# Optimization experiments

Measured on AMD Instinct MI355X. Metric: run time of the kernel, lower is better.

## Reference

```python
"""Hybrid bidirectional encoder layer: parallel differential-attention and bidirectional HGRN2 branches
merged by per-channel sigmoid gates, followed by a squared-ReLU MLP, with sandwich RMSNorm.

Inputs:  x_prompt (BATCH, SEQ, D_MODEL), x_sample (DEC_BATCH, DEC_SEQ, D_MODEL), shared weights.
Outputs: (y_prompt (BATCH, SEQ, D_MODEL), y_sample (DEC_BATCH, DEC_SEQ, D_MODEL)).
"""
import math
import jax, jax.numpy as jnp
from jax import lax
import numpy as np

D_MODEL = 1024
BATCH = 4
SEQ = 4096
DEPTH = 1
DEC_BATCH = 8
DEC_SEQ = 8192

A_HEADS = 8
A_HEAD_DIM = 64
A_VALUE_DIM = 2 * A_HEAD_DIM
A_QK = A_HEADS * 2 * A_HEAD_DIM
A_WIDTH = A_HEADS * A_VALUE_DIM
Q_BLOCK = 128
NUM_BUCKETS = 32
MAX_DISTANCE = 128
G_HEADS = 8
G_KEY_DIM = 128
G_VALUE_DIM = 128
G_KWIDTH = G_HEADS * G_KEY_DIM
G_VWIDTH = G_HEADS * G_VALUE_DIM
CHUNK = 64
D_FF = 4 * D_MODEL
EPS = 1e-6

IN_SPLITS = (A_QK, A_QK, A_WIDTH, G_KWIDTH, G_KWIDTH, G_KWIDTH, G_VWIDTH, G_VWIDTH, D_MODEL, D_MODEL)
IN_WIDTH = sum(IN_SPLITS)
SPLIT_IDX = tuple(int(s) for s in np.cumsum(IN_SPLITS)[:-1])


def rmsnorm(x, g):
    xf = x.astype(jnp.float32)
    y = xf * lax.rsqrt(jnp.mean(xf * xf, axis=-1, keepdims=True) + EPS)
    return (y * g.astype(jnp.float32)).astype(x.dtype)


def t5_bucket(rel):
    nb = NUM_BUCKETS // 2
    ret = (rel > 0).astype(jnp.int32) * nb
    n = jnp.abs(rel)
    max_exact = nb // 2
    is_small = n < max_exact
    nf = jnp.maximum(n, 1).astype(jnp.float32)
    large = max_exact + (jnp.log(nf / max_exact) / math.log(MAX_DISTANCE / max_exact)
                         * (nb - max_exact)).astype(jnp.int32)
    large = jnp.minimum(large, nb - 1)
    return ret + jnp.where(is_small, n, large)


def diff_attention(q, k, v, rel_bias, lam, lam_init, g_sub):
    B, T = q.shape[0], q.shape[1]
    nblk = T // Q_BLOCK
    scale = A_HEAD_DIM ** -0.5
    kpos = jnp.arange(T, dtype=jnp.int32)
    qb = q.reshape(B, nblk, Q_BLOCK, A_HEADS, 2, A_HEAD_DIM).transpose(1, 0, 2, 3, 4, 5)
    starts = jnp.arange(nblk, dtype=jnp.int32) * Q_BLOCK

    def block(args):
        qblk, start = args
        s = jnp.einsum('bqhcd,bkhcd->bhcqk', qblk, k).astype(jnp.float32) * scale
        qpos = start + jnp.arange(Q_BLOCK, dtype=jnp.int32)
        bucket = t5_bucket(kpos[None, :] - qpos[:, None])
        bias = jnp.transpose(rel_bias[bucket].astype(jnp.float32), (2, 0, 1))
        p = jax.nn.softmax(s + bias[None, :, None], axis=-1)
        w = p[:, :, 0] - lam * p[:, :, 1]
        return jnp.einsum('bhqk,bkhv->bqhv', w.astype(v.dtype), v)

    o = lax.map(block, (qb, starts))
    o = o.transpose(1, 0, 2, 3, 4).reshape(B, T, A_HEADS, A_VALUE_DIM)
    o = rmsnorm(o, g_sub) * (1.0 - lam_init)
    return o.reshape(B, T, A_WIDTH)


def gla_chunk_scan(q, k, v, g):
    B, H, T, dk = q.shape
    dv = v.shape[-1]
    n = T // CHUNK

    def chunks(a):
        return jnp.moveaxis(a.reshape(B, H, n, CHUNK, a.shape[-1]), 2, 0)

    mask = jnp.tril(jnp.ones((CHUNK, CHUNK), dtype=bool))[..., None]

    def step(S, inp):
        qc, kc, vc, gc = inp
        b = jnp.cumsum(gc, axis=-2)
        diff = b[..., :, None, :] - b[..., None, :, :]
        decay = jnp.where(mask, jnp.exp(jnp.where(mask, diff, 0.0)), 0.0)
        A = jnp.einsum('bhtk,bhsk,bhtsk->bhts', qc, kc, decay)
        o = (jnp.einsum('bhtk,bhkv->bhtv', qc * jnp.exp(b), S)
             + jnp.einsum('bhts,bhsv->bhtv', A, vc))
        bl = b[..., -1:, :]
        S = (jnp.exp(bl)[..., 0, :, None] * S
             + jnp.einsum('bhsk,bhsv->bhkv', kc * jnp.exp(bl - b), vc))
        return S, o

    S0 = jnp.zeros((B, H, dk, dv), jnp.float32)
    _, o = lax.scan(step, S0, (chunks(q), chunks(k), chunks(v), chunks(g)))
    return jnp.moveaxis(o, 0, 2).reshape(B, H, T, dv)


def hgrn2_bidir(q, zf_fwd, zf_bwd, i, og, lb_f, lb_b, g_out):
    B, T = q.shape[0], q.shape[1]

    def heads(a, d):
        return a.astype(jnp.float32).reshape(B, T, G_HEADS, d).transpose(0, 2, 1, 3)

    qh = heads(q, G_KEY_DIM)
    vh = heads(i, G_VALUE_DIM)

    def direction(zf, lb, flip):
        f = lb + (1.0 - lb) * jax.nn.sigmoid(zf.astype(jnp.float32))
        kh = heads(1.0 - f, G_KEY_DIM)
        gh = heads(jnp.log(f), G_KEY_DIM)
        if flip:
            o = gla_chunk_scan(jnp.flip(qh, 2), jnp.flip(kh, 2), jnp.flip(vh, 2), jnp.flip(gh, 2))
            return jnp.flip(o, 2)
        return gla_chunk_scan(qh, kh, vh, gh)

    o = direction(zf_fwd, lb_f, False) + direction(zf_bwd, lb_b, True)
    o = o.transpose(0, 2, 1, 3)
    gate = jax.nn.silu(og.astype(jnp.float32)).reshape(B, T, G_HEADS, G_VALUE_DIM)
    o = rmsnorm(o, g_out) * gate
    return o.reshape(B, T, G_VWIDTH).astype(q.dtype)


def encoder_layer(x, l, rel_bias, g_mix_pre, w_in, lam_q1, lam_k1, lam_q2, lam_k2, g_attn_sub,
                  lb_fwd, lb_bwd, g_hgrn_out, w_proj_a, w_proj_b, w_out, g_mix_post,
                  g_mlp_pre, w_mlp_up, w_mlp_down, g_mlp_post):
    B, T = x.shape[0], x.shape[1]
    h = rmsnorm(x, g_mix_pre[l])
    proj = h @ w_in[l]
    aq, ak, av, gq, gff, gfb, gi, gog, ga, gb = jnp.split(proj, SPLIT_IDX, axis=-1)

    lam_init = 0.8 - 0.6 * math.exp(-0.3 * l)
    lam = (jnp.exp(jnp.sum(lam_q1[l].astype(jnp.float32) * lam_k1[l].astype(jnp.float32)))
           - jnp.exp(jnp.sum(lam_q2[l].astype(jnp.float32) * lam_k2[l].astype(jnp.float32)))
           + lam_init)
    o_a = diff_attention(aq.reshape(B, T, A_HEADS, 2, A_HEAD_DIM),
                         ak.reshape(B, T, A_HEADS, 2, A_HEAD_DIM),
                         av.reshape(B, T, A_HEADS, A_VALUE_DIM),
                         rel_bias, lam, lam_init, g_attn_sub[l])

    lb_f = jnp.cumsum(jax.nn.softmax(lb_fwd.astype(jnp.float32), axis=0), axis=0)[l]
    lb_b = jnp.cumsum(jax.nn.softmax(lb_bwd.astype(jnp.float32), axis=0), axis=0)[l]
    o_b = hgrn2_bidir(gq, gff, gfb, gi, gog, lb_f, lb_b, g_hgrn_out[l])

    merged = jax.nn.sigmoid(ga) * (o_a @ w_proj_a[l]) + jax.nn.sigmoid(gb) * (o_b @ w_proj_b[l])
    x = x + rmsnorm(merged @ w_out[l], g_mix_post[l])

    h = rmsnorm(x, g_mlp_pre[l])
    u = jnp.square(jax.nn.relu(h @ w_mlp_up[l]))
    return x + rmsnorm(u @ w_mlp_down[l], g_mlp_post[l])


def setup_inputs(seed: int = 0) -> dict:
    key = jax.random.key(seed)
    ks = jax.random.split(key, 24)
    nrm = jax.random.normal

    def gain(k, d):
        return 1.0 + 0.05 * nrm(k, (DEPTH, d), jnp.float32)

    return {
        'x_prompt': nrm(ks[0], (BATCH, SEQ, D_MODEL), jnp.float32),
        'x_sample': nrm(ks[1], (DEC_BATCH, DEC_SEQ, D_MODEL), jnp.float32),
        'rel_bias': 0.5 * nrm(ks[2], (NUM_BUCKETS, A_HEADS), jnp.float32),
        'g_mix_pre': gain(ks[3], D_MODEL),
        'w_in': nrm(ks[4], (DEPTH, D_MODEL, IN_WIDTH), jnp.float32) * D_MODEL ** -0.5,
        'lam_q1': 0.1 * nrm(ks[5], (DEPTH, A_HEAD_DIM), jnp.float32),
        'lam_k1': 0.1 * nrm(ks[6], (DEPTH, A_HEAD_DIM), jnp.float32),
        'lam_q2': 0.1 * nrm(ks[7], (DEPTH, A_HEAD_DIM), jnp.float32),
        'lam_k2': 0.1 * nrm(ks[8], (DEPTH, A_HEAD_DIM), jnp.float32),
        'g_attn_sub': gain(ks[9], A_VALUE_DIM),
        'lb_fwd': 0.5 * nrm(ks[10], (DEPTH + 1, G_KWIDTH), jnp.float32),
        'lb_bwd': 0.5 * nrm(ks[11], (DEPTH + 1, G_KWIDTH), jnp.float32),
        'g_hgrn_out': gain(ks[12], G_VALUE_DIM),
        'w_proj_a': nrm(ks[13], (DEPTH, A_WIDTH, D_MODEL), jnp.float32) * A_WIDTH ** -0.5,
        'w_proj_b': nrm(ks[14], (DEPTH, G_VWIDTH, D_MODEL), jnp.float32) * G_VWIDTH ** -0.5,
        'w_out': nrm(ks[15], (DEPTH, D_MODEL, D_MODEL), jnp.float32) * D_MODEL ** -0.5,
        'g_mix_post': gain(ks[16], D_MODEL),
        'g_mlp_pre': gain(ks[17], D_MODEL),
        'w_mlp_up': nrm(ks[18], (DEPTH, D_MODEL, D_FF), jnp.float32) * D_MODEL ** -0.5,
        'w_mlp_down': nrm(ks[19], (DEPTH, D_FF, D_MODEL), jnp.float32) * D_FF ** -0.5,
        'g_mlp_post': gain(ks[20], D_MODEL),
    }


def reference(x_prompt, x_sample, rel_bias, g_mix_pre, w_in, lam_q1, lam_k1, lam_q2, lam_k2,
              g_attn_sub, lb_fwd, lb_bwd, g_hgrn_out, w_proj_a, w_proj_b, w_out, g_mix_post,
              g_mlp_pre, w_mlp_up, w_mlp_down, g_mlp_post):
    def trunk(x):
        for l in range(DEPTH):
            x = encoder_layer(x, l, rel_bias, g_mix_pre, w_in, lam_q1, lam_k1, lam_q2, lam_k2,
                              g_attn_sub, lb_fwd, lb_bwd, g_hgrn_out, w_proj_a, w_proj_b, w_out,
                              g_mix_post, g_mlp_pre, w_mlp_up, w_mlp_down, g_mlp_post)
        return x

    y_prompt = trunk(x_prompt)
    y_sample = trunk(x_sample)
    return (y_prompt, y_sample)
```

## Files before the change

kernel.hip:

```cpp
#include <hip/hip_runtime.h>
#include <hip/hip_cooperative_groups.h>
#include <cstdio>
#include <cstdint>
namespace cg = cooperative_groups;

#ifndef N_LAUNCH_MODE
#define N_LAUNCH_MODE 1
#endif

#define LAS __attribute__((address_space(3)))
typedef unsigned short bf16_t;
typedef short bf16x8 __attribute__((ext_vector_type(8)));
typedef float f32x4 __attribute__((ext_vector_type(4)));
typedef float f32x16 __attribute__((ext_vector_type(16)));
typedef unsigned u32x4 __attribute__((ext_vector_type(4)));
typedef unsigned u32x2 __attribute__((ext_vector_type(2)));
typedef float f32x2_t __attribute__((ext_vector_type(2)));
typedef __bf16 bf16x2_t __attribute__((ext_vector_type(2)));

constexpr int D = 1024, NPROJ = 10240, FF = 4096;
constexpr int MR = 16384;
constexpr int NROUND = 5;
constexpr float EPS = 1e-6f;
constexpr float LOG2E = 1.4426950408889634f;
// ... 195 lines not shown
#undef PG8_LDB
#undef PG8_MMA
#undef PG8_WAIT_V
#undef PG8_WAIT_L
#undef PG8_BAR
#undef PG8_SCHED
}
}

struct Params {
    const float* in[21];
    float* out;
    unsigned char* ws;
    int ph_lo, ph_hi;
};
enum { I_XP = 0, I_XS, I_RELB, I_GPRE, I_WIN, I_LQ1, I_LK1, I_LQ2, I_LK2, I_GSUB, I_LBF, I_LBB, I_GHO, I_WPA, I_WPB, I_WOUT, I_GPOST, I_GMPRE, I_WUP, I_WDN, I_GMPOST };

constexpr int LDS_BYTES = 151552;

__device__ __forceinline__ float wave_sum(float v) {
#pragma unroll
    for (int o = 1; o < 64; o <<= 1) v += __shfl_xor(v, o);
    return v;
}
__device__ __forceinline__ float half_sum(float v) {
#pragma unroll
    for (int o = 1; o < 32; o <<= 1) v += __shfl_xor(v, o);
    return v;
}

__device__ __forceinline__ void p0_transpose_item(const float* W, int K, int N, bf16_t* WT, LAS float* scr, int item, int lane, bool scale_q) {
    const int nblk = N / 32, kb = item / nblk, nb = item % nblk, k0 = 64 * kb, n0 = 32 * nb;
    const float sc = (scale_q && n0 < 1024) ? QSCALE : 1.f;
#pragma unroll 8
    for (int i = 0; i < 32; ++i) { const int kk = 2 * i + (lane >> 5); scr[kk * 33 + (lane & 31)] = W[(size_t)(k0 + kk) * N + n0 + (lane & 31)] * sc; }
    asm volatile("s_waitcnt lgkmcnt(0)" ::: "memory");
    const int c = lane & 7;
#pragma unroll
    for (int j = 0; j < 4; ++j) { const int n = (lane >> 3) + 8 * j; const LAS float* s = scr + (8 * c) * 33 + n;
        u32x4 o; o.x = cvtpk(s[0 * 33], s[1 * 33]); o.y = cvtpk(s[2 * 33], s[3 * 33]); o.z = cvtpk(s[4 * 33], s[5 * 33]); o.w = cvtpk(s[6 * 33], s[7 * 33]);
        *(u32x4*)(WT + (size_t)(n0 + n) * K + k0 + 8 * c) = o; }
    asm volatile("s_waitcnt lgkmcnt(0)" ::: "memory");
}

__device__ __forceinline__ void row_prenorm(const float* xrow, const float* g, bf16_t* orow, int lane) {
    f32x4 v[4]; float s = 0.f;
#pragma unroll
    for (int j = 0; j < 4; ++j) { v[j] = *(const f32x4*)(xrow + 4 * lane + 256 * j); s += (v[j].x * v[j].x + v[j].y * v[j].y) + (v[j].z * v[j].z + v[j].w * v[j].w); }
    const float r = 1.f / sqrtf(wave_sum(s) * (1.f / D) + EPS);
#pragma unroll
    for (int j = 0; j < 4; ++j) { const f32x4 gg = *(const f32x4*)(g + 4 * lane + 256 * j);
        u32x2 w; w.x = cvtpk(v[j].x * r * gg.x, v[j].y * r * gg.y); w.y = cvtpk(v[j].z * r * gg.z, v[j].w * r * gg.w);
        *(u32x2*)(orow + 4 * lane + 256 * j) = w; }
}
__device__ __forceinline__ void row_normres1(const float* xrow, const bf16_t* yrow, const float* g1, const float* g2, float* outrow, bf16_t* hrow, int lane) {
    f32x4 y[4]; float s = 0.f;
#pragma unroll
    for (int j = 0; j < 4; ++j) { const u32x2 w = *(const u32x2*)(yrow + 4 * lane + 256 * j);
        y[j] = (f32x4){bf2f(w.x & 0xffffu), bf2f(w.x >> 16), bf2f(w.y & 0xffffu), bf2f(w.y >> 16)};
        s += (y[j].x * y[j].x + y[j].y * y[j].y) + (y[j].z * y[j].z + y[j].w * y[j].w); }
    const float r = 1.f / sqrtf(wave_sum(s) * (1.f / D) + EPS);
    float s2 = 0.f;
#pragma unroll
    for (int j = 0; j < 4; ++j) { const f32x4 xx = *(const f32x4*)(xrow + 4 * lane + 256 * j); const f32x4 gg = *(const f32x4*)(g1 + 4 * lane + 256 * j);
        y[j] = xx + y[j] * r * gg; *(f32x4*)(outrow + 4 * lane + 256 * j) = y[j];
        s2 += (y[j].x * y[j].x + y[j].y * y[j].y) + (y[j].z * y[j].z + y[j].w * y[j].w); }
    const float r2 = 1.f / sqrtf(wave_sum(s2) * (1.f / D) + EPS);
#pragma unroll
    for (int j = 0; j < 4; ++j) { const f32x4 gg = *(const f32x4*)(g2 + 4 * lane + 256 * j);
        u32x2 w; w.x = cvtpk(y[j].x * r2 * gg.x, y[j].y * r2 * gg.y); w.y = cvtpk(y[j].z * r2 * gg.z, y[j].w * r2 * gg.w);
        *(u32x2*)(hrow + 4 * lane + 256 * j) = w; }
}
__device__ __forceinline__ void row_final(const bf16_t* yrow, const float* g, float* outrow, int lane) {
    f32x4 y[4]; float s = 0.f;
#pragma unroll
    for (int j = 0; j < 4; ++j) { const u32x2 w = *(const u32x2*)(yrow + 4 * lane + 256 * j);
        y[j] = (f32x4){bf2f(w.x & 0xffffu), bf2f(w.x >> 16), bf2f(w.y & 0xffffu), bf2f(w.y >> 16)};
        s += (y[j].x * y[j].x + y[j].y * y[j].y) + (y[j].z * y[j].z + y[j].w * y[j].w); }
    const float r = 1.f / sqrtf(wave_sum(s) * (1.f / D) + EPS);
#pragma unroll
    for (int j = 0; j < 4; ++j) { const f32x4 xx = *(const f32x4*)(outrow + 4 * lane + 256 * j); const f32x4 gg = *(const f32x4*)(g + 4 * lane + 256 * j);
        *(f32x4*)(outrow + 4 * lane + 256 * j) = xx + y[j] * r * gg; }
}
__device__ __forceinline__ void row_hgrn_fin(const float* of, const float* ob, const bf16_t* ogrow, const float* gout, bf16_t* orow, int lane) {
#pragma unroll
    for (int j = 0; j < 4; ++j) {
        const int col = 4 * lane + 256 * j;
        f32x4 v = *(const f32x4*)(of + col) + *(const f32x4*)(ob + col);
        const float ss = half_sum((v.x * v.x + v.y * v.y) + (v.z * v.z + v.w * v.w));
        const float r = 1.f / sqrtf(ss * (1.f / 128.f) + EPS);
        const f32x4 gg = *(const f32x4*)(gout + (col & 127));
        const u32x2 w = *(const u32x2*)(ogrow + col);
        const float g0 = bf2f(w.x & 0xffffu), g1 = bf2f(w.x >> 16), g2 = bf2f(w.y & 0xffffu), g3 = bf2f(w.y >> 16);
        u32x2 o; o.x = cvtpk(v.x * r * gg.x * g0 * sigmoidf_(g0), v.y * r * gg.y * g1 * sigmoidf_(g1));
        o.y = cvtpk(v.z * r * gg.z * g2 * sigmoidf_(g2), v.w * r * gg.w * g3 * sigmoidf_(g3));
        *(u32x2*)(orow + col) = o;
    }
}

constexpr int AT_K0 = 0, AT_V0 = 24576, AT_TAB = 73728;
__device__ __forceinline__ int t5_bucket_dev(int rel) {
    const int n = rel < 0 ? -rel : rel; const int ret = rel > 0 ? 16 : 0;
    int b;
    if (n < 8) b = n; else if (n < 12) b = 8; else if (n < 16) b = 9; else if (n < 23) b = 10; else if (n < 32) b = 11; else if (n < 46) b = 12; else if (n < 64) b = 13; else if (n < 91) b = 14; else b = 15;
    return ret + b;
}
__device__ __forceinline__ void attn_item(LAS unsigned char* lds, const bf16_t* proj, const bf16_t* vT, bf16_t* oa, float* stash, const float* relb, const float* gsub, float lam,
                                          int s, int h, int qb, int T) {
    int tid_ = threadIdx.x; asm volatile("" : "+v"(tid_));
    const int tid = tid_, lane = tid & 63, r32 = lane & 31, hi = lane >> 5; const int wid = __builtin_amdgcn_readfirstlane(tid >> 6);
    const int NT = T / 64;
    const size_t rowbase = (size_t)s * T;
    LAS float* tab = (LAS float*)(lds + AT_TAB);
    __syncthreads();
    for (int i = tid; i < 257; i += 512) tab[i] = relb[t5_bucket_dev(i - 128) * 8 + h] * LOG2E;
    const float EL = fexp2(relb[15 * 8 + h] * LOG2E), ERi = fexp2(-relb[31 * 8 + h] * LOG2E);
    const int qlo = qb * 256 + wid * 32;
    const size_t qrow = rowbase + qlo + r32;
    const bf16_t* vsrc[2];
#pragma unroll
    for (int i = 0; i < 2; ++i) { const int cv = wid + 8 * i; vsrc[i] = vT + ((size_t)(s * 8 + h) * 128 + 32 * (cv >> 2) + (lane & 31)) * T + 16 * (cv & 3) + 8 * (lane >> 5); }
#define GLDS(gp, off) __builtin_amdgcn_global_load_lds((const unsigned*)(gp), (LAS unsigned*)(lds + (off)), 16, 0, 0)
#define WAITBAR(N) asm volatile("s_waitcnt vmcnt(" #N ") lgkmcnt(0)\n\ts_barrier" ::: "memory")
    float* st = stash + ((size_t)blockIdx.x * 512 + tid) * 64;
#define TCLS(t) (((t) * 64 + 63 - qlo <= -128) ? 0 : (((t) * 64 - (qlo + 31) >= 128) ? 2 : 1))
#pragma unroll 1
    for (int c = 0; c < 2; ++c) {
        bf16x8 qr[4];
#pragma unroll
        for (int d0 = 0; d0 < 4; ++d0) qr[d0] = *(const bf16x8*)(proj + qrow * NPROJ + C_AQ + h * 128 + c * 64 + 16 * d0 + 8 * hi);
        const bf16_t* ksrc = proj + (rowbase + lane) * NPROJ + C_AK + h * 128 + c * 64 + wid * 8;
        f32x16 o[4];
#pragma unroll
        for (int i = 0; i < 4; ++i)
#pragma unroll
            for (int r = 0; r < 16; ++r) o[i][r] = 0.f;
        float l = 0.f;
        __syncthreads();
        {
            GLDS(ksrc, AT_K0 + wid * 1024); GLDS(ksrc + (size_t)64 * NPROJ, AT_K0 + 8192 + wid * 1024);
            GLDS(vsrc[0], AT_V0 + wid * 1024); GLDS(vsrc[1], AT_V0 + (wid + 8) * 1024);
            GLDS(vsrc[0], AT_V0 + 2 * 16384 + wid * 1024); GLDS(vsrc[1], AT_V0 + 2 * 16384 + (wid + 8) * 1024);
        }
        WAITBAR(0);
        u32x4 pwp[4];
#pragma unroll
        for (int i = 0; i < 4; ++i) pwp[i] = (u32x4){0u, 0u, 0u, 0u};
        int cls_m1 = TCLS(0), cls_m2 = cls_m1;
        int s0 = 0, s1 = 1, s2 = 2;
#define SB0() __builtin_amdgcn_sched_barrier(0)
#pragma unroll 1
        for (int kt = 0; kt < NT; ++kt) {
            {
                const int ktk = min(kt + 2, NT - 1), ktv = min(kt + 1, NT - 1);
                GLDS(ksrc + (size_t)ktk * 64 * NPROJ, AT_K0 + s2 * 8192 + wid * 1024);
                GLDS(vsrc[0] + ktv * 64, AT_V0 + s1 * 16384 + wid * 1024); GLDS(vsrc[1] + ktv * 64, AT_V0 + s1 * 16384 + (wid + 8) * 1024);
            }
            const int cls = TCLS(kt);
            if (cls != cls_m1) { l *= (cls_m1 == 0) ? EL : ERi; }
            if (cls_m1 != cls_m2) { const float f = (cls_m2 == 0) ? EL : ERi;
#pragma unroll
                for (int i = 0; i < 4; ++i)
#pragma unroll
                    for (int r = 0; r < 16; ++r) o[i][r] *= f; }
            cls_m2 = cls_m1; cls_m1 = cls;
            const LAS unsigned char* Kb = lds + AT_K0 + s0 * 8192; const LAS unsigned char* Vb = lds + AT_V0 + s2 * 16384 + hi * 512 + r32 * 16;
            bf16x8 vf[2][4];
#pragma unroll
            for (int dvb = 0; dvb < 4; ++dvb) vf[0][dvb] = *(const LAS bf16x8*)(Vb + (dvb * 4 + 0) * 1024);
            f32x16 pc0, pc1;
#pragma unroll
            for (int r = 0; r < 16; ++r) { pc0[r] = 0.f; pc1[r] = 0.f; }
            {
                bf16x8 ka[4][2];
#pragma unroll
                for (int d0 = 0; d0 < 4; ++d0) { ka[d0][0] = *(const LAS bf16x8*)(Kb + d0 * 2048 + hi * 1024 + r32 * 16); ka[d0][1] = *(const LAS bf16x8*)(Kb + d0 * 2048 + hi * 1024 + 512 + r32 * 16); }
#pragma unroll
                for (int d0 = 0; d0 < 4; ++d0) {
                    pc0 = __builtin_amdgcn_mfma_f32_32x32x16_bf16(ka[d0][0], qr[d0], pc0, 0, 0, 0);
                    pc1 = __builtin_amdgcn_mfma_f32_32x32x16_bf16(ka[d0][1], qr[d0], pc1, 0, 0, 0);
                }
            }
            if (cls == 1) {
                const int qpos = qlo + r32, k0 = kt * 64;
#pragma unroll
                for (int r = 0; r < 16; ++r) {
                    const int rel0 = k0 + crow(r, hi) - qpos, rel1 = rel0 + 32;
                    const int i0 = min(max(rel0, -128), 128) + 128, i1 = min(max(rel1, -128), 128) + 128;
                    pc0[r] += tab[i0]; pc1[r] += tab[i1];
                }
            }
            SB0();
#pragma unroll
            for (int ks = 0; ks < 4; ++ks) {
                if (ks < 3) {
#pragma unroll
                    for (int dvb = 0; dvb < 4; ++dvb) vf[(ks + 1) & 1][dvb] = *(const LAS bf16x8*)(Vb + (dvb * 4 + ks + 1) * 1024);
                }
#pragma unroll
                for (int dvb = 0; dvb < 4; ++dvb) {
                    o[dvb] = __builtin_amdgcn_mfma_f32_32x32x16_bf16(vf[ks & 1][dvb], __builtin_bit_cast(bf16x8, pwp[ks]), o[dvb], 0, 0, 0);
                    const int g = ks * 4 + dvb;
                    if (g < 8) { pc0[2 * g] = fexp2(pc0[2 * g]); pc0[2 * g + 1] = fexp2(pc0[2 * g + 1]); }
                    else { pc1[2 * g - 16] = fexp2(pc1[2 * g - 16]); pc1[2 * g - 15] = fexp2(pc1[2 * g - 15]); }
                    SB0();
                }
            }
            float sa = 0.f, sb = 0.f;
#pragma unroll
            for (int r = 0; r < 16; ++r) { sa += pc0[r]; sb += pc1[r]; }
            l += sa + sb;
#pragma unroll
            for (int i = 0; i < 4; ++i) { pwp[0][i] = cvtpk(pc0[2 * i], pc0[2 * i + 1]); pwp[1][i] = cvtpk(pc0[8 + 2 * i], pc0[8 + 2 * i + 1]);
                                          pwp[2][i] = cvtpk(pc1[2 * i], pc1[2 * i + 1]); pwp[3][i] = cvtpk(pc1[8 + 2 * i], pc1[8 + 2 * i + 1]); }
            WAITBAR(3);
            { const int t_ = s0; s0 = s1; s1 = s2; s2 = t_; }
        }
        {
            if (cls_m1 != cls_m2) { const float f = (cls_m2 == 0) ? EL : ERi;
#pragma unroll
                for (int i = 0; i < 4; ++i)
#pragma unroll
                    for (int r = 0; r < 16; ++r) o[i][r] *= f; }
            asm volatile("s_waitcnt vmcnt(0)" ::: "memory");
            const LAS unsigned char* Vb = lds + AT_V0 + s2 * 16384;
#pragma unroll
            for (int ks = 0; ks < 4; ++ks)
#pragma unroll
                for (int dvb = 0; dvb < 4; ++dvb) {
                    const bf16x8 vf = *(const LAS bf16x8*)(Vb + (dvb * 4 + ks) * 1024 + hi * 512 + r32 * 16);
                    o[dvb] = __builtin_amdgcn_mfma_f32_32x32x16_bf16(vf, __builtin_bit_cast(bf16x8, pwp[ks]), o[dvb], 0, 0, 0);
                }
        }
#undef SB0
        l += __shfl_xor(l, 32);
        const float rl = 1.f / l;
        if (c == 0) {
#pragma unroll
            for (int i = 0; i < 4; ++i)
#pragma unroll
                for (int g = 0; g < 4; ++g) *(f32x4*)(st + i * 16 + 4 * g) = (f32x4){o[i][4 * g] * rl, o[i][4 * g + 1] * rl, o[i][4 * g + 2] * rl, o[i][4 * g + 3] * rl};
        } else {
            float ss = 0.f;
#pragma unroll
            for (int i = 0; i < 4; ++i)
#pragma unroll
                for (int g = 0; g < 4; ++g) { const f32x4 s0 = *(const f32x4*)(st + i * 16 + 4 * g);
#pragma unroll
                    for (int j = 0; j < 4; ++j) { const float v = s0[j] - lam * (o[i][4 * g + j] * rl); o[i][4 * g + j] = v; ss += v * v; } }
            ss += __shfl_xor(ss, 32);
            const float rn = 0.8f / sqrtf(ss * (1.f / 128.f) + EPS);
            bf16_t* orow = oa + qrow * D + h * 128;
#pragma unroll
            for (int i = 0; i < 4; ++i)
#pragma unroll
                for (int g = 0; g < 4; ++g) { const int dv = 32 * i + 8 * g + 4 * hi; const f32x4 gg = *(const f32x4*)(gsub + dv);
                    u32x2 w; w.x = cvtpk(o[i][4 * g] * rn * gg.x, o[i][4 * g + 1] * rn * gg.y); w.y = cvtpk(o[i][4 * g + 2] * rn * gg.z, o[i][4 * g + 3] * rn * gg.w);
                    *(u32x2*)(orow + dv) = w; }
        }
    }
#undef TCLS
#undef GLDS
#undef WAITBAR
}

constexpr int HG_QT = 0, HG_KT = 17408, HG_QH = 34816, HG_VT = 52224, HG_DIR = 70656;
constexpr int HG_HS = 2 * HG_DIR;
static_assert(HG_HS + 2048 <= LDS_BYTES, "HGRN LDS map");
struct HgIds { int tid, lane, r32, hi, wid, d, k, half, wq; };
__device__ __forceinline__ HgIds hg_ids() {
    int tid_ = threadIdx.x; asm volatile("" : "+v"(tid_));
    HgIds I; I.tid = tid_; I.lane = tid_ & 63; I.r32 = I.lane & 31; I.hi = I.lane >> 5; I.wid = __builtin_amdgcn_readfirstlane(tid_ >> 6);
    I.d = tid_ >> 8; I.k = tid_ & 127; I.half = (tid_ >> 7) & 1; I.wq = I.wid & 3; return I;
}
__device__ __forceinline__ void hgrn_a_item(LAS unsigned char* lds, const bf16_t* proj, bf16_t* SB, float* DEC, const float* lbfw, const float* lbbw, int s, int h, int c, int T) {
    const HgIds I = hg_ids(); const int d = I.d, k = I.k, half = I.half, r32 = I.r32, hi = I.hi;
    LAS unsigned char* L = lds + d * HG_DIR; LAS float* hs = (LAS float*)(lds + HG_HS);
    const float* lbw = d ? lbbw : lbfw;
    const float lb = sigmoidf_(lbw[h * 128 + k] - lbw[1024 + h * 128 + k]), omlb = 1.f - lb;
    const size_t rowbase = (size_t)s * T; const int NC = T / 64;
    const int zcol = (d ? C_GFB : C_GFF) + h * 128 + k, vcol = C_GI + h * 128 + k;
    float g2[32], kk[32]; float run = 0.f;
    {
        unsigned zr[32], vr[32];
#pragma unroll
        for (int ii = 0; ii < 32; ++ii) { const int i = 32 * half + ii; const int tk = d ? (T - 1 - (64 * c + i)) : (64 * c + i); const bf16_t* rp = proj + (rowbase + tk) * NPROJ;
            zr[ii] = rp[zcol]; vr[ii] = rp[vcol]; }
#pragma unroll
        for (int q4 = 0; q4 < 4; ++q4) { u32x4 w;
#pragma unroll
            for (int e = 0; e < 4; ++e) w[e] = vr[8 * q4 + 2 * e] | (vr[8 * q4 + 2 * e + 1] << 16);
            *(LAS u32x4*)(L + HG_VT + k * 144 + (32 * half + 8 * q4) * 2) = w; }
#pragma unroll
        for (int ii = 0; ii < 32; ++ii) { const float sg = sigmoidf_(bf2f(zr[ii])); const float f = lb + omlb * sg;
            kk[ii] = omlb * (1.f - sg); run += flog2(f); g2[ii] = run; }
    }
    hs[(d * 2 + half) * 128 + k] = run;
    __syncthreads();
    const float h0 = hs[(d * 2 + 0) * 128 + k], blast = h0 + hs[(d * 2 + 1) * 128 + k];
    const float boff = half ? h0 : 0.f;
    const size_t slot = ((size_t)((s * 8 + h) * 2 + d)) * NC + c;
    if (half == 0) DEC[slot * 128 + k] = fexp2(blast);
    {
        unsigned ktt[32];
#pragma unroll
        for (int ii = 0; ii < 32; ++ii) ktt[ii] = f2bf(kk[ii] * fexp2(blast - (g2[ii] + boff)));
#pragma unroll
        for (int q4 = 0; q4 < 4; ++q4) { u32x4 w;
#pragma unroll
            for (int e = 0; e < 4; ++e) w[e] = ktt[8 * q4 + 2 * e] | (ktt[8 * q4 + 2 * e + 1] << 16);
            *(LAS u32x4*)(L + HG_QT + k * 144 + (32 * half + 8 * q4) * 2) = w; }
    }
    __syncthreads();
    f32x16 acc[4];
#pragma unroll
    for (int i = 0; i < 4; ++i)
#pragma unroll
        for (int r = 0; r < 16; ++r) acc[i][r] = 0.f;
#pragma unroll
    for (int ks = 0; ks < 4; ++ks) {
        const bf16x8 vf = *(const LAS bf16x8*)(L + HG_VT + (32 * I.wq + r32) * 144 + (16 * ks + 8 * hi) * 2);
#pragma unroll
        for (int kb = 0; kb < 4; ++kb) {
            const bf16x8 kf = *(const LAS bf16x8*)(L + HG_QT + (32 * kb + r32) * 144 + (16 * ks + 8 * hi) * 2);
            acc[kb] = __builtin_amdgcn_mfma_f32_32x32x16_bf16(vf, kf, acc[kb], 0, 0, 0);
        }
    }
    bf16_t* sp = SB + slot * 16384;
#pragma unroll
    for (int kb = 0; kb < 4; ++kb)
#pragma unroll
        for (int r = 0; r < 16; ++r) sp[(32 * I.wq + crow(r, hi)) * 128 + 32 * kb + r32] = f2bf(acc[kb][r]);
    __syncthreads();
}
__device__ __forceinline__ void hgrn_scan_item(bf16_t* SB, const float* DEC, int chain, int part, int NC) {
    int tid_ = threadIdx.x; asm volatile("" : "+v"(tid_));
    const int e = part * 512 + tid_, dv = e >> 4, k8 = (e & 15) * 8;
    bf16_t* sp = SB + (size_t)chain * NC * 16384 + dv * 128 + k8; const float* dp = DEC + (size_t)chain * NC * 128 + k8;
    float st[8];
#pragma unroll
    for (int j = 0; j < 8; ++j) st[j] = 0.f;
#pragma unroll 4
    for (int c = 0; c < NC; ++c) {
        const u32x4 w = *(const u32x4*)(sp + (size_t)c * 16384);
        const f32x4 d0 = *(const f32x4*)(dp + (size_t)c * 128), d1 = *(const f32x4*)(dp + (size_t)c * 128 + 4);
        u32x4 o; o.x = cvtpk(st[0], st[1]); o.y = cvtpk(st[2], st[3]); o.z = cvtpk(st[4], st[5]); o.w = cvtpk(st[6], st[7]);
        *(u32x4*)(sp + (size_t)c * 16384) = o;
        st[0] = d0.x * st[0] + bf2f(w.x & 0xffffu); st[1] = d0.y * st[1] + bf2f(w.x >> 16); st[2] = d0.z * st[2] + bf2f(w.y & 0xffffu); st[3] = d0.w * st[3] + bf2f(w.y >> 16);
        st[4] = d1.x * st[4] + bf2f(w.z & 0xffffu); st[5] = d1.y * st[5] + bf2f(w.z >> 16); st[6] = d1.z * st[6] + bf2f(w.w & 0xffffu); st[7] = d1.w * st[7] + bf2f(w.w >> 16);
    }
}
__device__ __forceinline__ void hgrn_c_item(LAS unsigned char* lds, const bf16_t* proj, const bf16_t* SB, float* opart, const float* lbfw, const float* lbbw, int s, int h, int c, int T) {
    const HgIds I = hg_ids(); const int d = I.d, k = I.k, half = I.half, r32 = I.r32, hi = I.hi, dvb = I.wq;
    LAS unsigned char* L = lds + d * HG_DIR; LAS float* hs = (LAS float*)(lds + HG_HS);
    const float* lbw = d ? lbbw : lbfw;
    const float lb = sigmoidf_(lbw[h * 128 + k] - lbw[1024 + h * 128 + k]), omlb = 1.f - lb;
    const size_t rowbase = (size_t)s * T; const int NC = T / 64;
    const int zcol = (d ? C_GFB : C_GFF) + h * 128 + k, qcol = C_GQ + h * 128 + k, vcol = C_GI + h * 128 + k;
    const size_t slot = ((size_t)((s * 8 + h) * 2 + d)) * NC + c;
    bf16x8 sf[8];
    { const bf16_t* sp = SB + slot * 16384 + (32 * dvb + r32) * 128 + 8 * hi;
#pragma unroll
      for (int ks = 0; ks < 8; ++ks) sf[ks] = *(const bf16x8*)(sp + 16 * ks); }
    float g2[32], kk[32]; unsigned qv[32]; float run = 0.f;
    {
        unsigned zr[32], vr[32];
#pragma unroll
        for (int ii = 0; ii < 32; ++ii) { const int i = 32 * half + ii; const int tk = d ? (T - 1 - (64 * c + i)) : (64 * c + i); const bf16_t* rp = proj + (rowbase + tk) * NPROJ;
            zr[ii] = rp[zcol]; qv[ii] = rp[qcol]; vr[ii] = rp[vcol]; }
#pragma unroll
        for (int q4 = 0; q4 < 4; ++q4) { u32x4 w;
#pragma unroll
            for (int e = 0; e < 4; ++e) w[e] = vr[8 * q4 + 2 * e] | (vr[8 * q4 + 2 * e + 1] << 16);
            *(LAS u32x4*)(L + HG_VT + k * 144 + (32 * half + 8 * q4) * 2) = w; }
#pragma unroll
        for (int ii = 0; ii < 32; ++ii) { const float sg = sigmoidf_(bf2f(zr[ii])); const float f = lb + omlb * sg;
            kk[ii] = omlb * (1.f - sg); run += flog2(f); g2[ii] = run; }
    }
    hs[(d * 2 + half) * 128 + k] = run;
    __syncthreads();
    const float cref = hs[(d * 2 + 0) * 128 + k];
    const float boff = half ? cref : 0.f;
#pragma unroll
    for (int ii = 0; ii < 32; ++ii) { const int i = 32 * half + ii; const float b = g2[ii] + boff, bb = b - cref;
        const float e1 = fexp2(fminf(bb, 100.f)), e2 = fexp2(fminf(-bb, 100.f)); const float qf = bf2f(qv[ii]);
        *(LAS bf16_t*)(L + HG_QT + i * 272 + k * 2) = f2bf(qf * e1); *(LAS bf16_t*)(L + HG_KT + i * 272 + k * 2) = f2bf(kk[ii] * e2);
        *(LAS bf16_t*)(L + HG_QH + i * 272 + k * 2) = f2bf(qf * fexp2(b)); }
    __syncthreads();
    f32x16 am;
#pragma unroll
    for (int r = 0; r < 16; ++r) am[r] = 0.f;
    const int tb = (dvb == 0 || dvb == 3) ? 0 : 1, sb = (dvb >= 2) ? 1 : 0;
    if (dvb < 3) {
#pragma unroll
        for (int ks = 0; ks < 8; ++ks) {
            const bf16x8 a = *(const LAS bf16x8*)(L + HG_QT + (32 * tb + r32) * 272 + (16 * ks + 8 * hi) * 2);
            const bf16x8 b = *(const LAS bf16x8*)(L + HG_KT + (32 * sb + r32) * 272 + (16 * ks + 8 * hi) * 2);
            am = __builtin_amdgcn_mfma_f32_32x32x16_bf16(a, b, am, 0, 0, 0);
        }
    }
    f32x16 o[2];
#pragma unroll
    for (int i = 0; i < 2; ++i)
#pragma unroll
        for (int r = 0; r < 16; ++r) o[i][r] = 0.f;
#pragma unroll
    for (int ks = 0; ks < 8; ++ks)
#pragma unroll
        for (int tb2 = 0; tb2 < 2; ++tb2) {
            const bf16x8 af = *(const LAS bf16x8*)(L + HG_QH + (32 * tb2 + r32) * 272 + (16 * ks + 8 * hi) * 2);
            o[tb2] = __builtin_amdgcn_mfma_f32_32x32x16_bf16(af, sf[ks], o[tb2], 0, 0, 0);
        }
    __syncthreads();
#pragma unroll
    for (int r = 0; r < 16; ++r) { const int t = 32 * tb + crow(r, hi), sc = 32 * sb + r32; const float v = (sc <= t) ? am[r] : 0.f;
        *(LAS bf16_t*)(L + HG_KT + t * 272 + sc * 2) = f2bf(v); }
    __syncthreads();
#pragma unroll
    for (int ks = 0; ks < 4; ++ks) {
        const bf16x8 vf = *(const LAS bf16x8*)(L + HG_VT + (32 * dvb + r32) * 144 + (16 * ks + 8 * hi) * 2);
#pragma unroll
        for (int tb2 = 0; tb2 < 2; ++tb2) {
            const bf16x8 af = *(const LAS bf16x8*)(L + HG_KT + (32 * tb2 + r32) * 272 + (16 * ks + 8 * hi) * 2);
            o[tb2] = __builtin_amdgcn_mfma_f32_32x32x16_bf16(af, vf, o[tb2], 0, 0, 0);
        }
    }
    float* op = opart + (size_t)d * MR * D;
#pragma unroll
    for (int tb2 = 0; tb2 < 2; ++tb2)
#pragma unroll
        for (int r = 0; r < 16; ++r) { const int i = 32 * tb2 + crow(r, hi); const int tk = d ? (T - 1 - (64 * c + i)) : (64 * c + i);
            op[(rowbase + tk) * D + h * 128 + 32 * dvb + r32] = o[tb2][r]; }
    __syncthreads();
}

#define RLX_AGENT __ATOMIC_RELAXED, __HIP_MEMORY_SCOPE_AGENT
#define XB_TMO      128
#define XB_XCNT(j)  (256  + 64 * (j))
#define XB_XSUB(j)  (1280 + 64 * (j))
#define XB_XGEN(j)  (2304 + 64 * (j))
#define XB_TOP      3328
#define XB_TOPGEN   3392
#define XCD_BAR_WORDS 3456
#define XB_SPIN_CAP (1u << 18)

__device__ __forceinline__ unsigned xb_ld(unsigned* p)              { return __hip_atomic_load(p, __ATOMIC_RELAXED, __HIP_MEMORY_SCOPE_AGENT); }
__device__ __forceinline__ unsigned xb_add(unsigned* p, unsigned v) { return __hip_atomic_fetch_add(p, v, __ATOMIC_RELAXED, __HIP_MEMORY_SCOPE_AGENT); }
__device__ __forceinline__ unsigned xb_xcc_id() { return (unsigned)__builtin_amdgcn_s_getreg((3 << 11) | 20) & 0xFu; }
#define XB_SPIN(cond, bar) do { unsigned _sp = 0; while (cond) { __builtin_amdgcn_s_sleep(1); \
    if ((++_sp & 255u) == 0u) { if (xb_ld(&(bar)[XB_TMO])) break; if (_sp > XB_SPIN_CAP) { atomicAdd(&(bar)[XB_TMO], 1u); break; } } } } while (0)

struct XcdBarrier {
    unsigned* bar; unsigned x;
    volatile LAS unsigned* st;
};

__device__ __forceinline__ XcdBarrier xcd_barrier_post(unsigned* bar, volatile LAS unsigned* st) {
    XcdBarrier b; b.bar = bar; b.x = xb_xcc_id(); b.st = st;
    if (threadIdx.x == 0) (void)xb_add(&bar[XB_XCNT(b.x)], 1u);
    return b;
}
__device__ __forceinline__ void xcd_barrier_complete(unsigned* bar, unsigned x, unsigned& nloc, unsigned& nx) {
    const unsigned G = gridDim.x * gridDim.y * gridDim.z;
    unsigned sum, cnt, mine, sp = 0u;
    for (;;) {
        sum = 0u; cnt = 0u; mine = 0u;
#pragma unroll
        for (unsigned j = 0; j < 16; ++j) { const unsigned c = xb_ld(&bar[XB_XCNT(j)]); sum += c; cnt += (c > 0u) ? 1u : 0u; mine = (j == x) ? c : mine; }
        if (sum == G) break;
        __builtin_amdgcn_s_sleep(1);
        if ((++sp & 255u) == 0u) { if (xb_ld(&bar[XB_TMO])) break; if (sp > XB_SPIN_CAP) { atomicAdd(&bar[XB_TMO], 1u); break; } }
    }
    nloc = mine > 0u ? mine : 1u; nx = cnt > 0u ? cnt : 1u;
}

__device__ __forceinline__ void xcd_barrier(const XcdBarrier& b) {
    asm volatile("s_waitcnt vmcnt(0)" ::: "memory");
    __syncthreads();
    if (threadIdx.x == 0) {
        unsigned* bar = b.bar;
        __builtin_amdgcn_s_waitcnt(0);
        unsigned nloc = b.st[0], nx = b.st[1];
        if (nloc == 0u) { xcd_barrier_complete(bar, b.x, nloc, nx); b.st[0] = nloc; b.st[1] = nx; }
        const unsigned old = xb_add(&bar[XB_XSUB(b.x)], 1u);
        const unsigned gen = old / nloc;
        if (old + 1u == (gen + 1u) * nloc) {
            __builtin_amdgcn_fence(__ATOMIC_RELEASE, "agent");
            asm volatile("s_waitcnt vmcnt(0)" ::: "memory");
            const unsigned og = xb_add(&bar[XB_TOP], 1u);
            const unsigned tg = og / nx;
            if (og + 1u == (tg + 1u) * nx) xb_add(&bar[XB_TOPGEN], 1u);
            else XB_SPIN(xb_ld(&bar[XB_TOPGEN]) == tg, bar);
            __builtin_amdgcn_fence(__ATOMIC_ACQUIRE, "agent");
            xb_add(&bar[XB_XGEN(b.x)], 1u);
            asm volatile("s_waitcnt vmcnt(0)" ::: "memory");
        } else {
            XB_SPIN(xb_ld(&bar[XB_XGEN(b.x)]) == gen, bar);
            __builtin_amdgcn_fence(__ATOMIC_ACQUIRE, "agent");
            asm volatile("s_waitcnt vmcnt(0)" ::: "memory");
        }
    }
    __syncthreads();
}


__global__ void __launch_bounds__(512) fwd_kernel(Params p) {
    extern __shared__ __attribute__((aligned(16))) unsigned char lds_raw[];
    LAS unsigned char* lds = (LAS unsigned char*)lds_raw;
    const int G = gridDim.x, bid = blockIdx.x;
    const int NGW = G * 8;
#define PHASE_IDS int tid = threadIdx.x; asm volatile("" : "+v"(tid)); const int lane = tid & 63; const int wave = __builtin_amdgcn_readfirstlane(tid >> 6); const int gw = bid * 8 + wave; (void)lane; (void)gw;
    unsigned char* ws = p.ws;
    unsigned* ctl = (unsigned*)(ws + WS_CTL);
    bf16_t* Win_t = (bf16_t*)(ws + WS_WIN); bf16_t* Wa_t = (bf16_t*)(ws + WS_WA); bf16_t* Wb_t = (bf16_t*)(ws + WS_WB); bf16_t* Wout_t = (bf16_t*)(ws + WS_WOUT);
    bf16_t* Wup_t = (bf16_t*)(ws + WS_WUP); bf16_t* Wdn_t = (bf16_t*)(ws + WS_WDN);
    bf16_t* HB = (bf16_t*)(ws + WS_HB); bf16_t* PROJ = (bf16_t*)(ws + WS_PROJ); bf16_t* U = (bf16_t*)(ws + WS_U); bf16_t* VT = (bf16_t*)(ws + WS_VT);
    bf16_t* OA = (bf16_t*)(ws + WS_OA); bf16_t* OB = (bf16_t*)(ws + WS_OB); bf16_t* MERGED = (bf16_t*)(ws + WS_MERGED); bf16_t* Y = (bf16_t*)(ws + WS_Y);
    float* OPART = (float*)(ws + WS_OPART); float* STASH = (float*)(ws + WS_STASH); bf16_t* SBUF = (bf16_t*)(ws + WS_SB); float* DEC = (float*)(ws + WS_DEC);
#if N_LAUNCH_MODE == 1
    cg::grid_group grid = cg::this_grid();
    volatile LAS unsigned* bst = (volatile LAS unsigned*)(lds + LDS_BYTES - 64);
    if (threadIdx.x == 0) { bst[0] = 0u; bst[1] = 0u; }
    __syncthreads();
    unsigned* barw = ctl + 4096;
    XcdBarrier xbar; xbar.bar = barw; xbar.x = 0; xbar.st = bst;
#define GRID_SYNC() do { if (ph == 1) { grid.sync(); xbar = xcd_barrier_post(barw, bst); } else xcd_barrier(xbar); } while (0)
#else
#define GRID_SYNC() do {} while (0)
#endif
    const int lo = p.ph_lo, hi = p.ph_hi;
    int ph = 0;
#define RUN_PHASE (ph >= lo && ph < hi)
#define END_PHASE do { ++ph; if (ph > lo && ph < hi) GRID_SYNC(); } while (0)

    if (RUN_PHASE) { PHASE_IDS
        if (bid == 0) { if (tid < 64) ctl[tid] = 0u; for (int i = tid; i < XCD_BAR_WORDS; i += 512) ctl[4096 + i] = 0u; }
        LAS float* scr = (LAS float*)(lds + wave * 16384);
        constexpr int I_IN = (D / 64) * (NPROJ / 32), I_SQ = (D / 64) * (D / 32), I_UP = (D / 64) * (FF / 32), I_DN = (FF / 64) * (D / 32);
        constexpr int NITEMS = I_IN + 3 * I_SQ + I_UP + I_DN;
        for (int it = gw; it < NITEMS; it += NGW) {
            int r = it;
            if (r < I_IN) { p0_transpose_item(p.in[I_WIN], D, NPROJ, Win_t, scr, r, lane, true); continue; } r -= I_IN;
            if (r < I_SQ) { p0_transpose_item(p.in[I_WPA], D, D, Wa_t, scr, r, lane, false); continue; } r -= I_SQ;
            if (r < I_SQ) { p0_transpose_item(p.in[I_WPB], D, D, Wb_t, scr, r, lane, false); continue; } r -= I_SQ;
            if (r < I_SQ) { p0_transpose_item(p.in[I_WOUT], D, D, Wout_t, scr, r, lane, false); continue; } r -= I_SQ;
            if (r < I_UP) { p0_transpose_item(p.in[I_WUP], D, FF, Wup_t, scr, r, lane, false); continue; } r -= I_UP;
            p0_transpose_item(p.in[I_WDN], FF, D, Wdn_t, scr, r, lane, false);
        }
        for (int m = gw; m < MR; m += NGW) row_prenorm(p.in[I_XP] + (size_t)m * D, p.in[I_GPRE], HB + (size_t)m * D, lane);
    }
    END_PHASE;

#pragma unroll 1
    for (int rnd = 0; rnd < NROUND; ++rnd) {
        const int T = rnd == 0 ? 4096 : 8192; const int nseq = MR / T;
        const float* xr = rnd == 0 ? p.in[I_XP] : p.in[I_XS] + (size_t)(rnd - 1) * MR * D;
        float* outr = p.out + (size_t)rnd * MR * D;
        if (RUN_PHASE) {
            pg8::Gemm g{HB, Win_t, MR, NPROJ, D}; pg8::StaticOrder S; S.init(MR, NPROJ, G, bid);
            pg8::Epi<1> E{PROJ, NPROJ, nullptr, 0, 0, VT, T};
            pg8::gemm_phase<pg8::Epi<1>, pg8::StaticOrder, true, true>(lds, g, S, E);
        }
        END_PHASE;
        if (RUN_PHASE) {
            const int nit = nseq * 8 * (T / 64);
            for (int it = bid; it < nit; it += G) { const int c = it % (T / 64), sh = it / (T / 64); hgrn_a_item(lds, PROJ, SBUF, DEC, p.in[I_LBF], p.in[I_LBB], sh / 8, sh % 8, c, T); }
        }
        END_PHASE;
        if (RUN_PHASE) {
            const int nit = nseq * 8 * 2 * 4;
            for (int it = bid; it < nit; it += G) hgrn_scan_item(SBUF, DEC, it >> 2, it & 3, T / 64);
        }
        END_PHASE;
        if (RUN_PHASE) { PHASE_IDS
            {
                const int nit = nseq * 8 * (T / 64);
                for (int it = bid; it < nit; it += G) { const int c = it % (T / 64), sh = it / (T / 64); hgrn_c_item(lds, PROJ, SBUF, OPART, p.in[I_LBF], p.in[I_LBB], sh / 8, sh % 8, c, T); }
            }
            float lam;
            { float a = p.in[I_LQ1][lane] * p.in[I_LK1][lane], b = p.in[I_LQ2][lane] * p.in[I_LK2][lane]; a = wave_sum(a); b = wave_sum(b); lam = expf(a) - expf(b) + 0.2f; }
            const int nqb = T / 256, nitems = nseq * 8 * nqb;
            LAS int* slot = (LAS int*)(lds + AT_TAB + 2048);
            if (G == 256) {
                const int xcd = bid & 7, j = bid >> 3;
                for (int i = 0; i < nitems / 256; ++i) {
                    const int li = i * 32 + j, sh = xcd + 8 * (li / nqb), qb = li % nqb;
                    attn_item(lds, PROJ, VT, OA, STASH, p.in[I_RELB], p.in[I_GSUB], lam, sh / 8, sh % 8, qb, T);
                }
            } else {
                for (;;) {
                    __syncthreads();
                    if (tid == 0) *slot = (int)atomicAdd(&ctl[rnd], 1u);
                    __syncthreads();
                    const int it = *slot;
                    if (it >= nitems) break;
                    const int qb = it % nqb, sh = it / nqb;
                    attn_item(lds, PROJ, VT, OA, STASH, p.in[I_RELB], p.in[I_GSUB], lam, sh / 8, sh % 8, qb, T);
                }
            }
        }
        END_PHASE;
        if (RUN_PHASE) { PHASE_IDS
            pg8::Gemm g{OA, Wa_t, MR, D, D}; pg8::StaticOrder S; S.init(MR, D, G, bid);
            pg8::Epi<2> E{MERGED, D, PROJ, NPROJ, C_GA, nullptr, 0};
            pg8::gemm_phase<pg8::Epi<2>, pg8::StaticOrder, true, true>(lds, g, S, E);
            for (int m = gw; m < MR; m += NGW)
                row_hgrn_fin(OPART + (size_t)m * D, OPART + (size_t)MR * D + (size_t)m * D, PROJ + (size_t)m * NPROJ + C_GOG, p.in[I_GHO], OB + (size_t)m * D, lane);
        }
        END_PHASE;
        if (RUN_PHASE) {
            pg8::Gemm g{OB, Wb_t, MR, D, D}; pg8::StaticOrder S; S.init(MR, D, G, bid);
            pg8::Epi<3> E{MERGED, D, PROJ, NPROJ, C_GB, nullptr, 0};
            pg8::gemm_phase<pg8::Epi<3>, pg8::StaticOrder, true, true>(lds, g, S, E);
        }
        END_PHASE;
        if (RUN_PHASE) {
            pg8::Gemm g{MERGED, Wout_t, MR, D, D}; pg8::StaticOrder S; S.init(MR, D, G, bid);
            pg8::Epi<0> E{Y, D, nullptr, 0, 0, nullptr, 0};
            pg8::gemm_phase<pg8::Epi<0>, pg8::StaticOrder, true, true>(lds, g, S, E);
        }
        END_PHASE;
        if (RUN_PHASE) { PHASE_IDS
            for (int m = gw; m < MR; m += NGW)
                row_normres1(xr + (size_t)m * D, Y + (size_t)m * D, p.in[I_GPOST], p.in[I_GMPRE], outr + (size_t)m * D, HB + (size_t)m * D, lane);
        }
        END_PHASE;
        if (RUN_PHASE) {
            pg8::Gemm g{HB, Wup_t, MR, FF, D}; pg8::StaticOrder S; S.init(MR, FF, G, bid);
            pg8::Epi<4> E{U, FF, nullptr, 0, 0, nullptr, 0};
            pg8::gemm_phase<pg8::Epi<4>, pg8::StaticOrder, true, true>(lds, g, S, E);
        }
        END_PHASE;
        if (RUN_PHASE) {
            pg8::Gemm g{U, Wdn_t, MR, D, FF}; pg8::StaticOrder S; S.init(MR, D, G, bid);
            pg8::Epi<0> E{Y, D, nullptr, 0, 0, nullptr, 0};
            pg8::gemm_phase<pg8::Epi<0>, pg8::StaticOrder, true, true>(lds, g, S, E);
        }
        END_PHASE;
        if (RUN_PHASE) { PHASE_IDS
            for (int m = gw; m < MR; m += NGW) row_final(Y + (size_t)m * D, p.in[I_GMPOST], outr + (size_t)m * D, lane);
            if (rnd + 1 < NROUND) {
                const float* xn = p.in[I_XS] + (size_t)rnd * MR * D;
                for (int m = gw; m < MR; m += NGW) row_prenorm(xn + (size_t)m * D, p.in[I_GPRE], HB + (size_t)m * D, lane);
            }
        }
        END_PHASE;
    }
}

constexpr int NPHASES = 1 + NROUND * 11;

extern "C" void kernel_launch(void* const* d_in, const int* in_sizes, int n_in, void* d_out, int out_size, void* d_ws, size_t ws_size, hipStream_t stream) {
    static int grid = 0;
    if (grid == 0) {
// ... 24 lines not shown
```

Measured before the change: 9.827 ms.

## Store HGRN partial outputs in bf16, swizzle attention K/V LDS, widen scan

Three changes. The HGRN forward and backward partial outputs are now written and read as bf16 instead of fp32, which halves that intermediate's traffic at some precision cost. The attention K/V tiles are loaded into LDS with an XOR-swizzled row/chunk layout and read through matching offsets, aiming to cut LDS bank conflicts. The HGRN chunk scan now has each thread handle 4 columns instead of 8 and preloads 8 chunks at a time, doubling the number of scan work items to raise parallelism and memory-level overlap.

```diff
diff --git a/kernel.hip b/kernel.hip
--- a/kernel.hip
+++ b/kernel.hip
@@ -301,11 +301,12 @@
     for (int j = 0; j < 4; ++j) { const f32x4 xx = *(const f32x4*)(outrow + 4 * lane + 256 * j); const f32x4 gg = *(const f32x4*)(g + 4 * lane + 256 * j);
         *(f32x4*)(outrow + 4 * lane + 256 * j) = xx + y[j] * r * gg; }
 }
-__device__ __forceinline__ void row_hgrn_fin(const float* of, const float* ob, const bf16_t* ogrow, const float* gout, bf16_t* orow, int lane) {
+__device__ __forceinline__ void row_hgrn_fin(const bf16_t* of, const bf16_t* ob, const bf16_t* ogrow, const float* gout, bf16_t* orow, int lane) {
 #pragma unroll
     for (int j = 0; j < 4; ++j) {
         const int col = 4 * lane + 256 * j;
-        f32x4 v = *(const f32x4*)(of + col) + *(const f32x4*)(ob + col);
+        const u32x2 wf = *(const u32x2*)(of + col), wb = *(const u32x2*)(ob + col);
+        f32x4 v = (f32x4){bf2f(wf.x & 0xffffu) + bf2f(wb.x & 0xffffu), bf2f(wf.x >> 16) + bf2f(wb.x >> 16), bf2f(wf.y & 0xffffu) + bf2f(wb.y & 0xffffu), bf2f(wf.y >> 16) + bf2f(wb.y >> 16)};
         const float ss = half_sum((v.x * v.x + v.y * v.y) + (v.z * v.z + v.w * v.w));
         const float r = 1.f / sqrtf(ss * (1.f / 128.f) + EPS);
         const f32x4 gg = *(const f32x4*)(gout + (col & 127));
@@ -336,9 +337,13 @@
     const float EL = fexp2(relb[15 * 8 + h] * LOG2E), ERi = fexp2(-relb[31 * 8 + h] * LOG2E);
     const int qlo = qb * 256 + wid * 32;
     const size_t qrow = rowbase + qlo + r32;
+    const int drow = lane >> 3, dchunk = (lane & 7) ^ drow;
     const bf16_t* vsrc[2];
 #pragma unroll
-    for (int i = 0; i < 2; ++i) { const int cv = wid + 8 * i; vsrc[i] = vT + ((size_t)(s * 8 + h) * 128 + 32 * (cv >> 2) + (lane & 31)) * T + 16 * (cv & 3) + 8 * (lane >> 5); }
+    for (int i = 0; i < 2; ++i) vsrc[i] = vT + ((size_t)(s * 8 + h) * 128 + 64 * i + 8 * wid + drow) * T + dchunk * 8;
+    int fo[4];
+#pragma unroll
+    for (int i = 0; i < 4; ++i) fo[i] = r32 * 128 + (((2 * i + hi) ^ (r32 & 7)) << 4);
 #define GLDS(gp, off) __builtin_amdgcn_global_load_lds((const unsigned*)(gp), (LAS unsigned*)(lds + (off)), 16, 0, 0)
 #define WAITBAR(N) asm volatile("s_waitcnt vmcnt(" #N ") lgkmcnt(0)\n\ts_barrier" ::: "memory")
     float* st = stash + ((size_t)blockIdx.x * 512 + tid) * 64;
@@ -348,7 +353,7 @@
         bf16x8 qr[4];
 #pragma unroll
         for (int d0 = 0; d0 < 4; ++d0) qr[d0] = *(const bf16x8*)(proj + qrow * NPROJ + C_AQ + h * 128 + c * 64 + 16 * d0 + 8 * hi);
-        const bf16_t* ksrc = proj + (rowbase + lane) * NPROJ + C_AK + h * 128 + c * 64 + wid * 8;
+        const bf16_t* ksrc = proj + (rowbase + 8 * wid + drow) * NPROJ + C_AK + h * 128 + c * 64 + dchunk * 8;
         f32x16 o[4];
 #pragma unroll
         for (int i = 0; i < 4; ++i)
@@ -383,17 +388,17 @@
 #pragma unroll
                     for (int r = 0; r < 16; ++r) o[i][r] *= f; }
             cls_m2 = cls_m1; cls_m1 = cls;
-            const LAS unsigned char* Kb = lds + AT_K0 + s0 * 8192; const LAS unsigned char* Vb = lds + AT_V0 + s2 * 16384 + hi * 512 + r32 * 16;
+            const LAS unsigned char* Kb = lds + AT_K0 + s0 * 8192; const LAS unsigned char* Vb = lds + AT_V0 + s2 * 16384;
             bf16x8 vf[2][4];
 #pragma unroll
-            for (int dvb = 0; dvb < 4; ++dvb) vf[0][dvb] = *(const LAS bf16x8*)(Vb + (dvb * 4 + 0) * 1024);
+            for (int dvb = 0; dvb < 4; ++dvb) vf[0][dvb] = *(const LAS bf16x8*)(Vb + dvb * 4096 + fo[0]);
             f32x16 pc0, pc1;
 #pragma unroll
             for (int r = 0; r < 16; ++r) { pc0[r] = 0.f; pc1[r] = 0.f; }
             {
                 bf16x8 ka[4][2];
 #pragma unroll
-                for (int d0 = 0; d0 < 4; ++d0) { ka[d0][0] = *(const LAS bf16x8*)(Kb + d0 * 2048 + hi * 1024 + r32 * 16); ka[d0][1] = *(const LAS bf16x8*)(Kb + d0 * 2048 + hi * 1024 + 512 + r32 * 16); }
+                for (int d0 = 0; d0 < 4; ++d0) { ka[d0][0] = *(const LAS bf16x8*)(Kb + fo[d0]); ka[d0][1] = *(const LAS bf16x8*)(Kb + 4096 + fo[d0]); }
 #pragma unroll
                 for (int d0 = 0; d0 < 4; ++d0) {
                     pc0 = __builtin_amdgcn_mfma_f32_32x32x16_bf16(ka[d0][0], qr[d0], pc0, 0, 0, 0);
@@ -414,7 +419,7 @@
             for (int ks = 0; ks < 4; ++ks) {
                 if (ks < 3) {
 #pragma unroll
-                    for (int dvb = 0; dvb < 4; ++dvb) vf[(ks + 1) & 1][dvb] = *(const LAS bf16x8*)(Vb + (dvb * 4 + ks + 1) * 1024);
+                    for (int dvb = 0; dvb < 4; ++dvb) vf[(ks + 1) & 1][dvb] = *(const LAS bf16x8*)(Vb + dvb * 4096 + fo[ks + 1]);
                 }
 #pragma unroll
                 for (int dvb = 0; dvb < 4; ++dvb) {
@@ -447,7 +452,7 @@
             for (int ks = 0; ks < 4; ++ks)
 #pragma unroll
                 for (int dvb = 0; dvb < 4; ++dvb) {
-                    const bf16x8 vf = *(const LAS bf16x8*)(Vb + (dvb * 4 + ks) * 1024 + hi * 512 + r32 * 16);
+                    const bf16x8 vf = *(const LAS bf16x8*)(Vb + dvb * 4096 + fo[ks]);
                     o[dvb] = __builtin_amdgcn_mfma_f32_32x32x16_bf16(vf, __builtin_bit_cast(bf16x8, pwp[ks]), o[dvb], 0, 0, 0);
                 }
         }
@@ -554,22 +559,26 @@
 }
 __device__ __forceinline__ void hgrn_scan_item(bf16_t* SB, const float* DEC, int chain, int part, int NC) {
     int tid_ = threadIdx.x; asm volatile("" : "+v"(tid_));
-    const int e = part * 512 + tid_, dv = e >> 4, k8 = (e & 15) * 8;
-    bf16_t* sp = SB + (size_t)chain * NC * 16384 + dv * 128 + k8; const float* dp = DEC + (size_t)chain * NC * 128 + k8;
-    float st[8];
-#pragma unroll
-    for (int j = 0; j < 8; ++j) st[j] = 0.f;
-#pragma unroll 4
-    for (int c = 0; c < NC; ++c) {
-        const u32x4 w = *(const u32x4*)(sp + (size_t)c * 16384);
-        const f32x4 d0 = *(const f32x4*)(dp + (size_t)c * 128), d1 = *(const f32x4*)(dp + (size_t)c * 128 + 4);
-        u32x4 o; o.x = cvtpk(st[0], st[1]); o.y = cvtpk(st[2], st[3]); o.z = cvtpk(st[4], st[5]); o.w = cvtpk(st[6], st[7]);
-        *(u32x4*)(sp + (size_t)c * 16384) = o;
-        st[0] = d0.x * st[0] + bf2f(w.x & 0xffffu); st[1] = d0.y * st[1] + bf2f(w.x >> 16); st[2] = d0.z * st[2] + bf2f(w.y & 0xffffu); st[3] = d0.w * st[3] + bf2f(w.y >> 16);
-        st[4] = d1.x * st[4] + bf2f(w.z & 0xffffu); st[5] = d1.y * st[5] + bf2f(w.z >> 16); st[6] = d1.z * st[6] + bf2f(w.w & 0xffffu); st[7] = d1.w * st[7] + bf2f(w.w >> 16);
-    }
-}
-__device__ __forceinline__ void hgrn_c_item(LAS unsigned char* lds, const bf16_t* proj, const bf16_t* SB, float* opart, const float* lbfw, const float* lbbw, int s, int h, int c, int T) {
+    const int e = part * 512 + tid_, dv = e >> 5, k4 = (e & 31) * 4;
+    bf16_t* sp = SB + (size_t)chain * NC * 16384 + dv * 128 + k4; const float* dp = DEC + (size_t)chain * NC * 128 + k4;
+    float st[4];
+#pragma unroll
+    for (int j = 0; j < 4; ++j) st[j] = 0.f;
+#pragma unroll 1
+    for (int c0 = 0; c0 < NC; c0 += 8) {
+        u32x2 w[8]; f32x4 dd[8];
+#pragma unroll
+        for (int j = 0; j < 8; ++j) { w[j] = *(const u32x2*)(sp + (size_t)(c0 + j) * 16384); dd[j] = *(const f32x4*)(dp + (size_t)(c0 + j) * 128); }
+#pragma unroll
+        for (int j = 0; j < 8; ++j) {
+            u32x2 o; o.x = cvtpk(st[0], st[1]); o.y = cvtpk(st[2], st[3]);
+            *(u32x2*)(sp + (size_t)(c0 + j) * 16384) = o;
+            st[0] = dd[j].x * st[0] + bf2f(w[j].x & 0xffffu); st[1] = dd[j].y * st[1] + bf2f(w[j].x >> 16);
+            st[2] = dd[j].z * st[2] + bf2f(w[j].y & 0xffffu); st[3] = dd[j].w * st[3] + bf2f(w[j].y >> 16);
+        }
+    }
+}
+__device__ __forceinline__ void hgrn_c_item(LAS unsigned char* lds, const bf16_t* proj, const bf16_t* SB, bf16_t* opart, const float* lbfw, const float* lbbw, int s, int h, int c, int T) {
     const HgIds I = hg_ids(); const int d = I.d, k = I.k, half = I.half, r32 = I.r32, hi = I.hi, dvb = I.wq;
     LAS unsigned char* L = lds + d * HG_DIR; LAS float* hs = (LAS float*)(lds + HG_HS);
     const float* lbw = d ? lbbw : lbfw;
@@ -644,12 +653,12 @@
             o[tb2] = __builtin_amdgcn_mfma_f32_32x32x16_bf16(af, vf, o[tb2], 0, 0, 0);
         }
     }
-    float* op = opart + (size_t)d * MR * D;
+    bf16_t* op = opart + (size_t)d * MR * D;
 #pragma unroll
     for (int tb2 = 0; tb2 < 2; ++tb2)
 #pragma unroll
         for (int r = 0; r < 16; ++r) { const int i = 32 * tb2 + crow(r, hi); const int tk = d ? (T - 1 - (64 * c + i)) : (64 * c + i);
-            op[(rowbase + tk) * D + h * 128 + 32 * dvb + r32] = o[tb2][r]; }
+            op[(rowbase + tk) * D + h * 128 + 32 * dvb + r32] = f2bf(o[tb2][r]); }
     __syncthreads();
 }
 
@@ -735,7 +744,7 @@
     bf16_t* Wup_t = (bf16_t*)(ws + WS_WUP); bf16_t* Wdn_t = (bf16_t*)(ws + WS_WDN);
     bf16_t* HB = (bf16_t*)(ws + WS_HB); bf16_t* PROJ = (bf16_t*)(ws + WS_PROJ); bf16_t* U = (bf16_t*)(ws + WS_U); bf16_t* VT = (bf16_t*)(ws + WS_VT);
     bf16_t* OA = (bf16_t*)(ws + WS_OA); bf16_t* OB = (bf16_t*)(ws + WS_OB); bf16_t* MERGED = (bf16_t*)(ws + WS_MERGED); bf16_t* Y = (bf16_t*)(ws + WS_Y);
-    float* OPART = (float*)(ws + WS_OPART); float* STASH = (float*)(ws + WS_STASH); bf16_t* SBUF = (bf16_t*)(ws + WS_SB); float* DEC = (float*)(ws + WS_DEC);
+    bf16_t* OPART = (bf16_t*)(ws + WS_OPART); float* STASH = (float*)(ws + WS_STASH); bf16_t* SBUF = (bf16_t*)(ws + WS_SB); float* DEC = (float*)(ws + WS_DEC);
 #if N_LAUNCH_MODE == 1
     cg::grid_group grid = cg::this_grid();
     volatile LAS unsigned* bst = (volatile LAS unsigned*)(lds + LDS_BYTES - 64);
@@ -787,8 +796,8 @@
         }
         END_PHASE;
         if (RUN_PHASE) {
-            const int nit = nseq * 8 * 2 * 4;
-            for (int it = bid; it < nit; it += G) hgrn_scan_item(SBUF, DEC, it >> 2, it & 3, T / 64);
+            const int nit = nseq * 8 * 2 * 8;
+            for (int it = bid; it < nit; it += G) hgrn_scan_item(SBUF, DEC, it >> 3, it & 7, T / 64);
         }
         END_PHASE;
         if (RUN_PHASE) { PHASE_IDS
```

After: 9.579 ms. -2.5%, faster.
